# Kernel tuning notes

Hardware: AMD Instinct MI355X
Metric: run time of the kernel (lower is better)

Reference implementation:

```python
"""Hybrid streaming encoder trunk: one inference step for two request groups sharing weights.

Each of DEPTH layers:
  xn = RMSNorm(x)
  z  = xn @ W_in   (single combined projection; columns partitioned into
       [u_A | v_A | B | C | h | gate_A | gate_B])
  Mixer A (gMLP spatial gating, 128-position chunks, GMLP_GROUPS head groups):
       u, v = GELU(u_A), LayerNorm(GELU(v_A));  a = u * (tril(W_s[g]) v + b_s[g])
  Mixer B (short gated convolution): bconv = B * causal_depthwise_conv3(C * h)
  merge: m = sigmoid(gate_A) * (a @ W_pA) + sigmoid(gate_B) * (bconv @ W_pB)
  x = x + m @ W_o
  x = x + SwiGLU(RMSNorm(x))
Final RMSNorm.

Inputs:
  x_prompt   (BATCH, SEQ, D_MODEL)         first SEQ frames of new streams (positions 0..SEQ-1)
  x_sample   (DEC_BATCH, DEC_SEQ, D_MODEL) next frames of running streams (positions PAST_LEN..)
  state_conv (DEPTH, DEC_BATCH, CONV_WIDTH-1, WIDTH_B)  last 2 conv-input rows (C*h) per layer
  weights (see setup_inputs)
Outputs (tuple):
  y_prompt          (BATCH, SEQ, D_MODEL)
  y_sample          (DEC_BATCH, DEC_SEQ, D_MODEL)
  new_conv_prompt   (DEPTH, BATCH, CONV_WIDTH-1, WIDTH_B)       conv state left by the prompt group
  new_conv_sample   (DEPTH, DEC_BATCH, CONV_WIDTH-1, WIDTH_B)   updated conv state of the sample group
  new_gmlp_v_sample (DEPTH, DEC_BATCH, DEC_SEQ, WIDTH_A)        v rows of the new (partial) gMLP chunk
"""
import jax, jax.numpy as jnp
from jax import lax
import numpy as np

D_MODEL = 1024
BATCH = 32
SEQ = 2048
DEPTH = 4
DEC_BATCH = 32
DEC_SEQ = 32

GMLP_CHUNK = 128
GMLP_GROUPS = 8
WIDTH_A = D_MODEL
GMLP_HEAD = WIDTH_A // GMLP_GROUPS
WIDTH_B = D_MODEL
CONV_WIDTH = 3
D_FF = ((8 * D_MODEL // 3 + 255) // 256) * 256
EPS = 1e-6
SPLITS = (WIDTH_A, WIDTH_A, WIDTH_B, WIDTH_B, WIDTH_B, D_MODEL, D_MODEL)
IN_COLS = sum(SPLITS)
SPLIT_IDX = tuple(int(i) for i in np.cumsum(SPLITS)[:-1])


def rmsnorm(x, g):
    xf = x.astype(jnp.float32)
    r = lax.rsqrt(jnp.mean(xf * xf, axis=-1, keepdims=True) + EPS)
    return (xf * r).astype(x.dtype) * g


def layernorm(x, g, b):
    xf = x.astype(jnp.float32)
    mu = jnp.mean(xf, axis=-1, keepdims=True)
    var = jnp.mean(jnp.square(xf - mu), axis=-1, keepdims=True)
    return ((xf - mu) * lax.rsqrt(var + EPS)).astype(x.dtype) * g + b


def spatial_gate(v, w_s, b_s):
    """Causal per-group position mixing inside 128-position chunks.
    v: (B, L, WIDTH_A), chunks start at position 0 of v. w_s: (G, 128, 128), b_s: (G, 128)."""
    bsz, L, _ = v.shape
    n_chunks = -(-L // GMLP_CHUNK)
    pad = n_chunks * GMLP_CHUNK - L
    vp = jnp.pad(v, ((0, 0), (0, pad), (0, 0)))
    vr = vp.reshape(bsz, n_chunks, GMLP_CHUNK, GMLP_GROUPS, GMLP_HEAD)
    mask = jnp.tril(jnp.ones((GMLP_CHUNK, GMLP_CHUNK), dtype=bool))
    ws = jnp.where(mask[None], w_s, jnp.zeros_like(w_s))
    out = jnp.einsum('gij,bcjgd->bcigd', ws, vr) + b_s.T[None, None, :, :, None]
    return out.reshape(bsz, n_chunks * GMLP_CHUNK, WIDTH_A)[:, :L]


def mixer(xn, conv_prev, w_in, ln_g, ln_b, w_s, b_s, conv_w, w_pa, w_pb, w_o):
    """xn: (B, L, D); conv_prev: (B, 2, WIDTH_B). Returns (out, new conv rows, v rows)."""
    z = xn @ w_in
    u_a, v_a, bg, cg, hh, ga, gb = jnp.split(z, SPLIT_IDX, axis=-1)
    u = jax.nn.gelu(u_a, approximate=False)
    v = layernorm(jax.nn.gelu(v_a, approximate=False), ln_g, ln_b)
    a = u * spatial_gate(v, w_s, b_s)
    L = xn.shape[1]
    xc = jnp.concatenate([conv_prev, cg * hh], axis=1)
    conv = conv_w[0] * xc[:, :L] + conv_w[1] * xc[:, 1:L + 1] + conv_w[2] * xc[:, 2:]
    bconv = bg * conv
    m = jax.nn.sigmoid(ga) * (a @ w_pa) + jax.nn.sigmoid(gb) * (bconv @ w_pb)
    return m @ w_o, xc[:, -(CONV_WIDTH - 1):], v


def swiglu(x, w_gate, w_up, w_down):
    return (jax.nn.silu(x @ w_gate) * (x @ w_up)) @ w_down


def trunk(x, conv_states, norm_mix, w_in, ln_g, ln_b, w_s, b_s, conv_w,
          w_pa, w_pb, w_o, norm_ffn, w_gate, w_up, w_down, norm_final):
    new_conv, new_v = [], []
    for l in range(DEPTH):
        mo, c_new, v_rows = mixer(rmsnorm(x, norm_mix[l]), conv_states[l], w_in[l], ln_g[l], ln_b[l],
                                  w_s[l], b_s[l], conv_w[l], w_pa[l], w_pb[l], w_o[l])
        x = x + mo
        x = x + swiglu(rmsnorm(x, norm_ffn[l]), w_gate[l], w_up[l], w_down[l])
        new_conv.append(c_new)
        new_v.append(v_rows)
    return rmsnorm(x, norm_final), jnp.stack(new_conv), jnp.stack(new_v)


def setup_inputs(seed: int = 0) -> dict:
    key = jax.random.key(seed)
    ks = jax.random.split(key, 20)
    f32 = jnp.float32
    def nrm(k, shape, scale):
        return jax.random.normal(k, shape, f32) * scale
    return {
        "x_prompt": nrm(ks[0], (BATCH, SEQ, D_MODEL), 1.0),
        "x_sample": nrm(ks[1], (DEC_BATCH, DEC_SEQ, D_MODEL), 1.0),
        "state_conv": nrm(ks[2], (DEPTH, DEC_BATCH, CONV_WIDTH - 1, WIDTH_B), 1.0),
        "norm_mix": 1.0 + nrm(ks[3], (DEPTH, D_MODEL), 0.02),
        "w_in": nrm(ks[4], (DEPTH, D_MODEL, IN_COLS), D_MODEL ** -0.5),
        "gmlp_ln_g": 1.0 + nrm(ks[5], (DEPTH, WIDTH_A), 0.02),
        "gmlp_ln_b": nrm(ks[6], (DEPTH, WIDTH_A), 0.02),
        "w_s": nrm(ks[7], (DEPTH, GMLP_GROUPS, GMLP_CHUNK, GMLP_CHUNK), GMLP_CHUNK ** -0.5),
        "b_s": 1.0 + nrm(ks[8], (DEPTH, GMLP_GROUPS, GMLP_CHUNK), 0.02),
        "conv_w": nrm(ks[9], (DEPTH, CONV_WIDTH, WIDTH_B), CONV_WIDTH ** -0.5),
        "w_pa": nrm(ks[10], (DEPTH, WIDTH_A, D_MODEL), WIDTH_A ** -0.5),
        "w_pb": nrm(ks[11], (DEPTH, WIDTH_B, D_MODEL), WIDTH_B ** -0.5),
        "w_o": nrm(ks[12], (DEPTH, D_MODEL, D_MODEL), 0.5 * D_MODEL ** -0.5),
        "norm_ffn": 1.0 + nrm(ks[13], (DEPTH, D_MODEL), 0.02),
        "w_gate": nrm(ks[14], (DEPTH, D_MODEL, D_FF), D_MODEL ** -0.5),
        "w_up": nrm(ks[15], (DEPTH, D_MODEL, D_FF), D_MODEL ** -0.5),
        "w_down": nrm(ks[16], (DEPTH, D_FF, D_MODEL), 0.5 * D_FF ** -0.5),
        "norm_final": 1.0 + nrm(ks[17], (D_MODEL,), 0.02),
    }


def reference(x_prompt, x_sample, state_conv, norm_mix, w_in, gmlp_ln_g, gmlp_ln_b, w_s, b_s,
              conv_w, w_pa, w_pb, w_o, norm_ffn, w_gate, w_up, w_down, norm_final):
    params = (norm_mix, w_in, gmlp_ln_g, gmlp_ln_b, w_s, b_s, conv_w,
              w_pa, w_pb, w_o, norm_ffn, w_gate, w_up, w_down, norm_final)
    zero_conv = jnp.zeros((DEPTH, x_prompt.shape[0], CONV_WIDTH - 1, WIDTH_B), dtype=x_prompt.dtype)
    y_prompt, new_conv_prompt, _ = trunk(x_prompt, zero_conv, *params)
    y_sample, new_conv_sample, new_gmlp_v_sample = trunk(x_sample, state_conv, *params)
    return (y_prompt, y_sample, new_conv_prompt, new_conv_sample, new_gmlp_v_sample)
```

## Files before the change

### kernel.hip

```cpp
#include <hip/hip_runtime.h>
#include <hip/hip_cooperative_groups.h>
#include <cstdio>
#include <cstdint>
namespace cg = cooperative_groups;

#ifndef PHASE_MASK
#define PHASE_MASK 511
#endif
#ifndef PROBE_DUP
#define PROBE_DUP 0
#endif
#ifndef MK_MULTI
#define MK_MULTI 0
#endif

constexpr int MP = 65536, MS = 1024, MT = MP + MS, DM = 1024, NL = 4, DFF = 2816, NIN = 7168;
constexpr float EPS = 1e-6f;
constexpr size_t OUT_YS = (size_t)MP * DM, OUT_NCP = OUT_YS + (size_t)MS * DM, OUT_NCS = OUT_NCP + (size_t)NL * 32 * 2 * DM, OUT_V = OUT_NCS + (size_t)NL * 32 * 2 * DM;
constexpr size_t OUT_TOTAL = OUT_V + (size_t)NL * 32 * 32 * DM;

constexpr size_t MiB = (size_t)1 << 20;
constexpr size_t WS_SSQM = 0, WS_SSQF = 5 * MiB, WS_LNS = 10 * MiB;
constexpr size_t WS_CTL = 20 * MiB, CTL_BYTES = 16384;
constexpr size_t WS_W = 24 * MiB;
// ... 10 lines not shown
#define PG8_LAS __attribute__((address_space(3)))
typedef unsigned short bf16_t;
typedef short bf16x8 __attribute__((ext_vector_type(8)));
typedef float f32x4 __attribute__((ext_vector_type(4)));
typedef float f32x2 __attribute__((ext_vector_type(2)));
typedef unsigned u32x4 __attribute__((ext_vector_type(4)));
typedef unsigned u32x2 __attribute__((ext_vector_type(2)));
constexpr int BM = 256, BK = 64, HALF = 128, HTB = HALF * BK * 2, STAGE_BYTES = 8 * HTB, NXCD = 8, WGM = 8;

__host__ __device__ __forceinline__ int lds_byte(int r, int c) { const int st = (r >> 4) * 2 + (c >> 5), rr = r & 15, cc = c & 31, ob = rr * 64 + cc * 2; return st * 1024 + (ob ^ (((ob >> 9) & 1) << 5)); }
__host__ __device__ __forceinline__ void stage_rc(int b, int& R, int& C) { const int st = b / 1024, sb = b % 1024, swz = sb ^ (((sb >> 9) & 1) << 5); R = (st >> 1) * 16 + swz / 64; C = (st & 1) * 32 + (swz % 64) / 2; }
__host__ __device__ __forceinline__ int perm32(int rho) { const int n = rho >> 4, i = rho & 15; return 8 * (i >> 2) + 4 * n + (i & 3); }

struct Unit { int pm, pn, half, rbase; };
struct Gemm { const bf16_t* A; const bf16_t* Bt; int M, N, K, lda, asplit_pn, asplit_off; };

struct StaticOrder {
    int nM, nN, nwg, G, c, ntot;
    __host__ __device__ void init(int M, int N, int G_, int c_) { nM = MP / BM; nN = N / BM; nwg = nM * nN; G = G_; c = c_; ntot = nwg + 2 * ((M / BM) - nM) * nN; }
    __host__ __device__ bool next(int i, Unit& u) const {
        const long L = (long)i * G + c; if (L >= ntot) return false;
        if (L >= nwg) { const int h = (int)L - nwg, hp = h / nN; u.pn = h - hp * nN; u.pm = nM + (hp >> 1); u.half = 1; u.rbase = u.pm * BM + (hp & 1) * HALF; return true; }
        int wgid = (int)L; { const int q = nwg / NXCD, r = nwg % NXCD, xcd = wgid % NXCD, off = wgid / NXCD; wgid = (xcd < r ? xcd * (q + 1) : r * (q + 1) + (xcd - r) * q) + off; }
        const int nig = WGM * nN, gid = wgid / nig, fm = gid * WGM, gsz = (nM - fm) < WGM ? (nM - fm) : WGM;
        u.pm = fm + ((wgid % nig) % gsz); u.pn = (wgid % nig) / gsz; u.half = 0; u.rbase = u.pm * BM; return true;
    }
    __device__ __forceinline__ void a_ready(const Unit&) const {}
    __device__ __forceinline__ void done(const Unit&) const {}
};

__host__ __device__ __forceinline__ size_t mt_off(int row, int col, int ncols) { return ((size_t)((row >> 4) * (ncols >> 5) + (col >> 5)) << 9) + (size_t)(((row & 15) << 5) + (col & 31)); }
__device__ __forceinline__ unsigned cvt_pk_bf16(float lo, float hi) { unsigned r; asm volatile("v_cvt_pk_bf16_f32 %0, %1, %2" : "=v"(r) : "v"(lo), "v"(hi)); return r; }
__device__ __forceinline__ float bf_lo(unsigned w) { return __uint_as_float(w << 16); }
__device__ __forceinline__ float bf_hi(unsigned w) { return __uint_as_float(w & 0xffff0000u); }
__device__ __forceinline__ f32x2 gelu_pk(f32x2 v) {
    const f32x2 av = __builtin_elementwise_abs(v), d = av * 0.2316418882f + 1.0f;
    f32x2 t; t.x = __builtin_amdgcn_rcpf(d.x); t.y = __builtin_amdgcn_rcpf(d.y);
    f32x2 q = t * 0.5307027145f + (-0.7265760135f); q = q * t + 0.7107068705f; q = q * t + (-0.142248368f); q = q * t + 0.127414796f; q = q * t;
    const f32x2 s = (v * v) * (-0.72134752044f);
    f32x2 e; e.x = __builtin_amdgcn_exp2f(s.x); e.y = __builtin_amdgcn_exp2f(s.y);
    const f32x2 m = v * (q * e), r = v - m;
    f32x2 o; o.x = v.x < 0.f ? m.x : r.x; o.y = v.y < 0.f ? m.y : r.y; return o;
}
__device__ __forceinline__ f32x4 gelu4(f32x4 v) { const f32x2 a = gelu_pk((f32x2){v[0], v[1]}), b = gelu_pk((f32x2){v[2], v[3]}); return (f32x4){a.x, a.y, b.x, b.y}; }
__device__ __forceinline__ float sigmoidf_(float x) { return __builtin_amdgcn_rcpf(1.0f + __builtin_amdgcn_exp2f(x * -1.44269504f)); }
__device__ __forceinline__ f32x4 sigmoid4(f32x4 v) { return (f32x4){sigmoidf_(v[0]), sigmoidf_(v[1]), sigmoidf_(v[2]), sigmoidf_(v[3])}; }
__device__ __forceinline__ u32x4 pack8(f32x4 v0, f32x4 v1) { u32x4 w; w.x = cvt_pk_bf16(v0[0], v0[1]); w.y = cvt_pk_bf16(v0[2], v0[3]); w.z = cvt_pk_bf16(v1[0], v1[1]); w.w = cvt_pk_bf16(v1[2], v1[3]); return w; }
__device__ __forceinline__ float rstd_of(const float* slots, int row) { const f32x4* s = (const f32x4*)(slots + (size_t)row * 16); const f32x4 t = (s[0] + s[1]) + (s[2] + s[3]);
    return __builtin_amdgcn_rsqf(((t[0] + t[1]) + (t[2] + t[3])) * (1.0f / 1024.0f) + EPS); }

__device__ __forceinline__ void wave_rstd(const float* slots, int rowbase, int lane, int fr, float (&rs)[2][4]) {
    float val[2];
    const f32x4* sa = (const f32x4*)(slots + (size_t)(rowbase + lane) * 16); const f32x4* sb = (const f32x4*)(slots + (size_t)(rowbase + HALF + lane) * 16);
    const f32x4 a0 = sa[0], a1 = sa[1], a2 = sa[2], a3 = sa[3], b0 = sb[0], b1 = sb[1], b2 = sb[2], b3 = sb[3];
    __builtin_amdgcn_sched_barrier(0);
    { const f32x4 t = (a0 + a1) + (a2 + a3); val[0] = __builtin_amdgcn_rsqf(((t[0] + t[1]) + (t[2] + t[3])) * (1.0f / 1024.0f) + EPS); }
    { const f32x4 t = (b0 + b1) + (b2 + b3); val[1] = __builtin_amdgcn_rsqf(((t[0] + t[1]) + (t[2] + t[3])) * (1.0f / 1024.0f) + EPS); }
#pragma unroll
    for (int ai = 0; ai < 2; ++ai)
#pragma unroll
        for (int m = 0; m < 4; ++m) rs[ai][m] = __shfl(val[ai], m * 16 + fr);
}
__device__ __forceinline__ f32x4 unpk_lo(u32x4 w) { return (f32x4){bf_lo(w[0]), bf_hi(w[0]), bf_lo(w[1]), bf_hi(w[1])}; }
__device__ __forceinline__ f32x4 unpk_hi(u32x4 w) { return (f32x4){bf_lo(w[2]), bf_hi(w[2]), bf_lo(w[3]), bf_hi(w[3])}; }

struct EpiA {
    static constexpr bool PERM = true, AFTER_DRAIN = false; static constexpr int NVM = 16;

    bf16_t* AB; bf16_t* GV; bf16_t* CH; const float* ssq; float* lns;
    __device__ __forceinline__ void operator()(const f32x4 (&acc)[2][2][4][2], const Unit& u, int wr, int wc, int fr, int fq) const {
        const int row0 = u.rbase + wr * 64 + fr, cw = wc * 32 + 8 * fq, pn = u.pn;
        float rsv[2][4]; wave_rstd(ssq, u.rbase + wr * 64, fr + 16 * fq, fr, rsv);
        if (pn < 4) {
#pragma unroll
            for (int ai = 0; ai < 2; ++ai)
#pragma unroll
                for (int m = 0; m < 4; ++m) { if (ai == 1 && u.half) continue; const int row = row0 + ai * HALF + m * 16; const float rs = rsv[ai][m]; bf16_t* rowp = AB + mt_off(row, pn * 256 + cw, 2048);
#pragma unroll
                    for (int bj = 0; bj < 2; ++bj) *(u32x4*)(rowp + bj * 4 * 512) = pack8(gelu4(acc[ai][bj][m][0] * rs), gelu4(acc[ai][bj][m][1] * rs)); }
        } else if (pn < 8) {
#pragma unroll
            for (int ai = 0; ai < 2; ++ai)
#pragma unroll
                for (int m = 0; m < 4; ++m) { if (ai == 1 && u.half) continue; const int row = row0 + ai * HALF + m * 16; const float rs = rsv[ai][m]; bf16_t* rowp = GV + (size_t)row * 1024 + (pn - 4) * 256 + cw;
                    float s = 0.f, q = 0.f;
#pragma unroll
                    for (int bj = 0; bj < 2; ++bj) { const u32x4 w = pack8(gelu4(acc[ai][bj][m][0] * rs), gelu4(acc[ai][bj][m][1] * rs)); *(u32x4*)(rowp + bj * HALF) = w;
#pragma unroll
                        for (int e = 0; e < 4; ++e) { const float a = bf_lo(w[e]), b = bf_hi(w[e]); s += a + b; q += a * a + b * b; } }
                    s += __shfl_xor(s, 16); s += __shfl_xor(s, 32); q += __shfl_xor(q, 16); q += __shfl_xor(q, 32);
                    if (fq == 0) *(f32x2*)(lns + ((size_t)row * 16 + (pn - 4) * 4 + wc) * 2) = (f32x2){s, q}; }
        } else if (pn < 12) {
#pragma unroll
            for (int ai = 0; ai < 2; ++ai)
#pragma unroll
                for (int m = 0; m < 4; ++m) { if (ai == 1 && u.half) continue; const int row = row0 + ai * HALF + m * 16; const float rs = rsv[ai][m]; bf16_t* rowp = AB + mt_off(row, 1024 + (pn - 8) * 256 + cw, 2048);
#pragma unroll
                    for (int bj = 0; bj < 2; ++bj) *(u32x4*)(rowp + bj * 4 * 512) = pack8(acc[ai][bj][m][0] * rs, acc[ai][bj][m][1] * rs); }
        } else {
#pragma unroll
            for (int ai = 0; ai < 2; ++ai)
#pragma unroll
                for (int m = 0; m < 4; ++m) { if (ai == 1 && u.half) continue; const int row = row0 + ai * HALF + m * 16; const float rs = rsv[ai][m]; const float rs2 = rs * rs;
                    *(u32x4*)(CH + (size_t)row * 1024 + (pn - 12) * 128 + cw) = pack8(acc[ai][0][m][0] * acc[ai][1][m][0] * rs2, acc[ai][0][m][1] * acc[ai][1][m][1] * rs2); }
        }
    }
};
struct EpiC {
    static constexpr bool PERM = true, AFTER_DRAIN = false; static constexpr int NVM = 16;

    bf16_t* T;
    __device__ __forceinline__ void operator()(const f32x4 (&acc)[2][2][4][2], const Unit& u, int wr, int wc, int fr, int fq) const {
        const int row0 = u.rbase + wr * 64 + fr, cw = u.pn * 256 + wc * 32 + 8 * fq;
#pragma unroll
        for (int ai = 0; ai < 2; ++ai)
#pragma unroll
            for (int m = 0; m < 4; ++m) { if (ai == 1 && u.half) continue; bf16_t* rowp = T + mt_off(row0 + ai * HALF + m * 16, cw, 2048);
#pragma unroll
                for (int bj = 0; bj < 2; ++bj) *(u32x4*)(rowp + bj * 4 * 512) = pack8(acc[ai][bj][m][0], acc[ai][bj][m][1]); }
    }
};
struct EpiD {
    static constexpr bool PERM = true, AFTER_DRAIN = false; static constexpr int NVM = 24;

    const bf16_t* T; bf16_t* MM; const float* ssq;
    __device__ __forceinline__ void operator()(const f32x4 (&acc)[2][2][4][2], const Unit& u, int wr, int wc, int fr, int fq) const {
        const int row0 = u.rbase + wr * 64 + fr, cw = u.pn * 128 + wc * 32 + 8 * fq;
        u32x4 tt[4][2];
#pragma unroll
        for (int m = 0; m < 4; ++m) { const bf16_t* tp = T + mt_off(row0 + m * 16, cw, 2048); tt[m][0] = *(const u32x4*)tp; tt[m][1] = *(const u32x4*)(tp + 32 * 512); }
        float rsv[2][4]; wave_rstd(ssq, u.rbase + wr * 64, fr + 16 * fq, fr, rsv);
#pragma unroll
        for (int ai = 0; ai < 2; ++ai) {
            if (ai == 1 && u.half) break;
            if (ai == 1) {
#pragma unroll
                for (int m = 0; m < 4; ++m) { const bf16_t* tp = T + mt_off(row0 + HALF + m * 16, cw, 2048); tt[m][0] = *(const u32x4*)tp; tt[m][1] = *(const u32x4*)(tp + 32 * 512); } }
#pragma unroll
            for (int m = 0; m < 4; ++m) { const int row = row0 + ai * HALF + m * 16; const float rs = rsv[ai][m];
                const u32x4 t1 = tt[m][0], t2 = tt[m][1];
                const f32x4 a0 = sigmoid4(acc[ai][0][m][0] * rs), a1 = sigmoid4(acc[ai][0][m][1] * rs), b0 = sigmoid4(acc[ai][1][m][0] * rs), b1 = sigmoid4(acc[ai][1][m][1] * rs);
                const f32x4 p0 = {bf_lo(t1[0]), bf_hi(t1[0]), bf_lo(t1[1]), bf_hi(t1[1])}, p1 = {bf_lo(t1[2]), bf_hi(t1[2]), bf_lo(t1[3]), bf_hi(t1[3])};
                const f32x4 q0 = {bf_lo(t2[0]), bf_hi(t2[0]), bf_lo(t2[1]), bf_hi(t2[1])}, q1 = {bf_lo(t2[2]), bf_hi(t2[2]), bf_lo(t2[3]), bf_hi(t2[3])};
                *(u32x4*)(MM + mt_off(row, cw, 1024)) = pack8(a0 * p0 + b0 * q0, a1 * p1 + b1 * q1); }
            asm volatile("" ::: "memory");
        }
    }
};
struct EpiRes {
    static constexpr bool PERM = true, AFTER_DRAIN = false; static constexpr int NVM = 24;

    bf16_t* xb; float* ssq;
    __device__ __forceinline__ void operator()(const f32x4 (&acc)[2][2][4][2], const Unit& u, int wr, int wc, int fr, int fq) const {
        const int row0 = u.rbase + wr * 64 + fr, cw = u.pn * BM + wc * 32 + 8 * fq;
#pragma unroll
        for (int ai = 0; ai < 2; ++ai) {
            if (ai == 1 && u.half) break;
            u32x4 xo[4][2];
#pragma unroll
            for (int m = 0; m < 4; ++m)
#pragma unroll
                for (int bj = 0; bj < 2; ++bj) xo[m][bj] = *(const u32x4*)(xb + mt_off(row0 + ai * HALF + m * 16, cw + bj * HALF, DM));
#pragma unroll
            for (int m = 0; m < 4; ++m) { const int row = row0 + ai * HALF + m * 16; float q = 0.f;
#pragma unroll
                for (int bj = 0; bj < 2; ++bj) { const u32x4 w = pack8(acc[ai][bj][m][0] + unpk_lo(xo[m][bj]), acc[ai][bj][m][1] + unpk_hi(xo[m][bj]));
                    *(u32x4*)(xb + mt_off(row, cw + bj * HALF, DM)) = w;
#pragma unroll
                    for (int e = 0; e < 4; ++e) { const float a = bf_lo(w[e]), b = bf_hi(w[e]); q += a * a + b * b; } }
                q += __shfl_xor(q, 16); q += __shfl_xor(q, 32);
                if (fq == 0) ssq[(size_t)row * 16 + u.pn * 4 + wc] = q; }
            asm volatile("" ::: "memory");
        }
    }
};
struct EpiF {
    static constexpr bool PERM = true, AFTER_DRAIN = false; static constexpr int NVM = 16;

    bf16_t* H; const float* ssq;
    __device__ __forceinline__ void operator()(const f32x4 (&acc)[2][2][4][2], const Unit& u, int wr, int wc, int fr, int fq) const {
        const int row0 = u.rbase + wr * 64 + fr, cw = u.pn * 128 + wc * 32 + 8 * fq;
        float rsv[2][4]; wave_rstd(ssq, u.rbase + wr * 64, fr + 16 * fq, fr, rsv);
#pragma unroll
        for (int ai = 0; ai < 2; ++ai)
#pragma unroll
            for (int m = 0; m < 4; ++m) { if (ai == 1 && u.half) continue; const int row = row0 + ai * HALF + m * 16; const float rs = rsv[ai][m];
                const f32x4 g0 = acc[ai][0][m][0] * rs, g1 = acc[ai][0][m][1] * rs, u0 = acc[ai][1][m][0] * rs, u1 = acc[ai][1][m][1] * rs;
// ... 148 lines not shown

__device__ __forceinline__ void transpose_tile(const float* __restrict__ src, int ld, int k0, int col0, const float* __restrict__ scale, bf16_t* __restrict__ dstbase, int n0, int K, float* t, int tid) {
    const int r = tid >> 4, c4 = tid & 15;
#pragma unroll
    for (int pass = 0; pass < 2; ++pass) { const int k = r + 32 * pass; const f32x4 v = *(const f32x4*)(src + (size_t)(k0 + k) * ld + col0 + 4 * c4); const float s = scale ? scale[k0 + k] : 1.0f;
        t[k * 65 + 4 * c4 + 0] = v[0] * s; t[k * 65 + 4 * c4 + 1] = v[1] * s; t[k * 65 + 4 * c4 + 2] = v[2] * s; t[k * 65 + 4 * c4 + 3] = v[3] * s; }
    __syncthreads();
    const int n = tid >> 3, kc = tid & 7; u32x4 w;
    w.x = cvt_pk_bf16(t[(8 * kc + 0) * 65 + n], t[(8 * kc + 1) * 65 + n]); w.y = cvt_pk_bf16(t[(8 * kc + 2) * 65 + n], t[(8 * kc + 3) * 65 + n]);
    w.z = cvt_pk_bf16(t[(8 * kc + 4) * 65 + n], t[(8 * kc + 5) * 65 + n]); w.w = cvt_pk_bf16(t[(8 * kc + 6) * 65 + n], t[(8 * kc + 7) * 65 + n]);
    const int nl = n0 + n, c5 = nl & 31, rho = 16 * ((c5 >> 2) & 1) + (((c5 >> 3) << 2) | (c5 & 3)), P = (nl & ~31) + rho;
    *(u32x4*)(dstbase + pg8::mt_off(P, k0 + 8 * kc, K)) = w;
    __syncthreads();
}
constexpr int IT_WIN = (NIN / 64) * 16, IT_WPAB = 32 * 16, IT_WO = 16 * 16, IT_WGU = (2 * DFF / 64) * 16, IT_WD = 16 * (DFF / 64), IT_LAYER = IT_WIN + IT_WPAB + IT_WO + IT_WGU + IT_WD;

__device__ __forceinline__ void p0_prologue(const Params& p, float* ldsf, int layer, int first, bool misc) {
    unsigned char* ws = p.ws;
    float* ssqm = (float*)(ws + WS_SSQM);
    int tid = threadIdx.x; asm volatile("" : "+v"(tid));
    const int G = gridDim.x, b = blockIdx.x;
    for (int it = b - first; it >= 0 && it < IT_LAYER; it += G - first) {
        const int l = layer; int r = it; unsigned char* lw = ws + WS_W + (size_t)l * LW_BYTES;
        if (r < IT_WIN) { const int ntile = r >> 4, kt = r & 15, n0 = ntile * 64; int col;
            if (n0 < 3072) col = n0; else if (n0 < 5120) { const int t = n0 - 3072; col = ((t & 128) ? 4096 : 3072) + (t >> 8) * 128 + (t & 127); } else { const int t = n0 - 5120; col = ((t & 128) ? 6144 : 5120) + (t >> 8) * 128 + (t & 127); }
            transpose_tile(p.w_in + (size_t)l * DM * NIN, NIN, kt * 64, col, p.norm_mix + l * DM, (bf16_t*)(lw + LW_WIN), n0, DM, ldsf, tid); continue; }
        r -= IT_WIN;
        if (r < IT_WPAB) { const int ntile = r >> 4, kt = r & 15, n0 = ntile * 64;
            const float* src = (n0 < 1024) ? p.w_pa + (size_t)l * DM * DM : p.w_pb + (size_t)l * DM * DM;
            transpose_tile(src, DM, kt * 64, n0 & 1023, nullptr, (bf16_t*)(lw + LW_WPAB), n0, DM, ldsf, tid); continue; }
        r -= IT_WPAB;
        if (r < IT_WO) { const int ntile = r >> 4, kt = r & 15, n0 = ntile * 64;
            transpose_tile(p.w_o + (size_t)l * DM * DM, DM, kt * 64, n0, nullptr, (bf16_t*)(lw + LW_WO), n0, DM, ldsf, tid); continue; }
        r -= IT_WO;
        if (r < IT_WGU) { const int ntile = r >> 4, kt = r & 15, n0 = ntile * 64;
            const float* src = ((n0 & 128) ? p.w_up : p.w_gate) + (size_t)l * DM * DFF; const int col = (n0 >> 8) * 128 + (n0 & 127);
            transpose_tile(src, DFF, kt * 64, col, p.norm_ffn + l * DM, (bf16_t*)(lw + LW_WGU), n0, DM, ldsf, tid); continue; }
        r -= IT_WGU;
        { const int ntile = r / (DFF / 64), kt = r % (DFF / 64), n0 = ntile * 64;
            transpose_tile(p.w_down + (size_t)l * DFF * DM, DM, kt * 64, n0, nullptr, (bf16_t*)(lw + LW_WD), n0, DFF, ldsf, tid); }
    }
    if (!misc) return;
    for (int i = b * 512 + tid; i < NL * 8 * 128 * 128; i += G * 512) {
        const int l = i >> 17, rem = i & 131071, ii = (rem >> 7) & 127, jj = rem & 127;
        const float* wsrc = p.w_s + (size_t)(i - rem);
        const int grp = rem >> 14;
        unsigned char* lw = ws + WS_W + (size_t)l * LW_BYTES;
        const float vp = (jj <= ii) ? p.w_s[i] : 0.f;
        const float vs = ((ii >> 5) == (jj >> 5) && (jj & 31) <= (ii & 31)) ? wsrc[grp * 16384 + (ii & 31) * 128 + (jj & 31)] : 0.f;
        ((bf16_t*)(lw + LW_WSP))[rem] = (bf16_t)(cvt_pk_bf16(vp, 0.f) & 0xffffu);
        ((bf16_t*)(lw + LW_WSS))[rem] = (bf16_t)(cvt_pk_bf16(vs, 0.f) & 0xffffu);
    }
    { const int wave = tid >> 6, lane = tid & 63; bf16_t* xb = (bf16_t*)(ws + WS_XB);
      for (int row = b * 8 + wave; row < MT; row += 2 * G * 8) {
          const int row2 = row + G * 8; const bool has2 = row2 < MT;
          const float* xr = (row < MP) ? p.x_prompt + (size_t)row * DM : p.x_sample + (size_t)(row - MP) * DM;
          const float* xr2 = has2 ? ((row2 < MP) ? p.x_prompt + (size_t)row2 * DM : p.x_sample + (size_t)(row2 - MP) * DM) : xr;
          f32x4 v[4], v2[4];
#pragma unroll
          for (int j = 0; j < 4; ++j) { v[j] = *(const f32x4*)(xr + 4 * (lane + 64 * j)); v2[j] = *(const f32x4*)(xr2 + 4 * (lane + 64 * j)); }
          float q = 0.f, q2 = 0.f;
#pragma unroll
          for (int j = 0; j < 4; ++j) { q += (v[j][0] * v[j][0] + v[j][1] * v[j][1]) + (v[j][2] * v[j][2] + v[j][3] * v[j][3]); q2 += (v2[j][0] * v2[j][0] + v2[j][1] * v2[j][1]) + (v2[j][2] * v2[j][2] + v2[j][3] * v2[j][3]);
              u32x2 w; w.x = cvt_pk_bf16(v[j][0], v[j][1]); w.y = cvt_pk_bf16(v[j][2], v[j][3]); *(u32x2*)(xb + pg8::mt_off(row, 4 * (lane + 64 * j), DM)) = w;
              if (has2) { u32x2 w2; w2.x = cvt_pk_bf16(v2[j][0], v2[j][1]); w2.y = cvt_pk_bf16(v2[j][2], v2[j][3]); *(u32x2*)(xb + pg8::mt_off(row2, 4 * (lane + 64 * j), DM)) = w2; } }
#pragma unroll
          for (int o = 32; o >= 1; o >>= 1) { q += __shfl_xor(q, o); q2 += __shfl_xor(q2, o); }
          if (lane < 4) { ((f32x4*)(ssqm + (size_t)row * 16))[lane] = (f32x4){lane == 0 ? q : 0.f, 0.f, 0.f, 0.f};
              if (has2) ((f32x4*)(ssqm + (size_t)row2 * 16))[lane] = (f32x4){lane == 0 ? q2 : 0.f, 0.f, 0.f, 0.f}; }
      } }
}

constexpr int VT_PITCH = 136;
__device__ __forceinline__ void gate_conv_phase(const Params& p, int l, unsigned char* lds) {
    unsigned char* ws = p.ws;
    const float* lns = (const float*)(ws + WS_LNS);
    bf16_t* AB = (bf16_t*)(ws + WS_AB); const bf16_t* GV = (const bf16_t*)(ws + WS_GV); const bf16_t* CH = (const bf16_t*)(ws + WS_CH);
    const unsigned char* lw = ws + WS_W + (size_t)l * LW_BYTES;
    bf16_t* vT = (bf16_t*)lds;
    float* mr = (float*)(lds + 128 * VT_PITCH * 2);
    int tid = threadIdx.x; asm volatile("" : "+v"(tid));
    const int lane = tid & 63, w = tid >> 6, fr = lane & 15, fq = lane >> 4;
    const int jg = tid >> 5, cq = tid & 31;
    const int ci = tid & 15;
    const int nks = (w >> 1) + 1;
    const int total = (MT / 128) * 8;
    int item = blockIdx.x; if (item >= total) return;
    const int g = item & 7, c0 = g * 128, irow = 16 * w + fr;
    const bf16_t* WsP = (const bf16_t*)(lw + LW_WSP) + g * 16384 + irow * 128 + 8 * fq;
    bf16x8 wf[4];
#pragma unroll
    for (int ks = 0; ks < 4; ++ks) wf[ks] = *(const bf16x8*)(WsP + 32 * ks);
    float bs = p.b_s[(l * 8 + g) * 128 + irow];
    const float* cwp = p.conv_w + (size_t)l * 3 * DM + c0 + 8 * ci;
    bool was_smp = false;
    f32x4 sl0, sl1; u32x2 gv[8]; u32x4 uu[4];
#define GC_LOAD(it) do { const int r0_ = ((it) >> 3) * 128; \
        const f32x4* sl_ = (const f32x4*)(lns + (size_t)(r0_ + (tid >> 2)) * 32 + (tid & 3) * 8); sl0 = sl_[0]; sl1 = sl_[1]; \
        _Pragma("unroll") for (int jj = 0; jj < 8; ++jj) gv[jj] = *(const u32x2*)(GV + (size_t)(r0_ + 8 * jg + jj) * DM + c0 + 4 * cq); } while (0)
#define GC_LOADU(it) do { const int r0_ = ((it) >> 3) * 128; \
        _Pragma("unroll") for (int pp = 0; pp < 4; ++pp) uu[pp] = *(const u32x4*)(AB + pg8::mt_off(r0_ + irow, c0 + 8 * fq, 2048) + 512 * pp); } while (0)
    GC_LOAD(item); GC_LOADU(item);
    for (;;) {
        const int ct = item >> 3, row0 = ct * 128; const bool smp = ct >= MP / 128;
        if (smp && !was_smp) {
            const bf16_t* WsS = (const bf16_t*)(lw + LW_WSS) + g * 16384 + irow * 128 + 8 * fq;
#pragma unroll
            for (int ks = 0; ks < 4; ++ks) wf[ks] = *(const bf16x8*)(WsS + 32 * ks);
            bs = p.b_s[(l * 8 + g) * 128 + (irow & 31)]; was_smp = true; }
        bf16_t* rowp = AB + pg8::mt_off(row0 + irow, c0 + 8 * fq, 2048);
        const f32x4 lg = *(const f32x4*)(p.ln_g + l * DM + c0 + 4 * cq), lb = *(const f32x4*)(p.ln_b + l * DM + c0 + 4 * cq);
        { float sm = (sl0[0] + sl0[2]) + (sl1[0] + sl1[2]), sq = (sl0[1] + sl0[3]) + (sl1[1] + sl1[3]);
          sm += __shfl_xor(sm, 1); sq += __shfl_xor(sq, 1); sm += __shfl_xor(sm, 2); sq += __shfl_xor(sq, 2);
          if ((tid & 3) == 0) { const float mean = sm * (1.0f / 1024.0f), var = sq * (1.0f / 1024.0f) - mean * mean; mr[2 * (tid >> 2)] = mean; mr[2 * (tid >> 2) + 1] = __builtin_amdgcn_rsqf(fmaxf(var, 0.f) + EPS); } }
        __syncthreads();
        { float v[8][4];
#pragma unroll
          for (int jj = 0; jj < 8; ++jj) { const float mean = mr[2 * (8 * jg + jj)], rstd = mr[2 * (8 * jg + jj) + 1];
              v[jj][0] = (bf_lo(gv[jj].x) - mean) * rstd * lg[0] + lb[0]; v[jj][1] = (bf_hi(gv[jj].x) - mean) * rstd * lg[1] + lb[1];
              v[jj][2] = (bf_lo(gv[jj].y) - mean) * rstd * lg[2] + lb[2]; v[jj][3] = (bf_hi(gv[jj].y) - mean) * rstd * lg[3] + lb[3];
              if (smp) *(f32x4*)(p.out + OUT_V + ((size_t)l * MS + (row0 + 8 * jg + jj - MP)) * DM + c0 + 4 * cq) = (f32x4){v[jj][0], v[jj][1], v[jj][2], v[jj][3]}; }
#pragma unroll
          for (int e = 0; e < 4; ++e) { u32x4 wv; wv.x = cvt_pk_bf16(v[0][e], v[1][e]); wv.y = cvt_pk_bf16(v[2][e], v[3][e]); wv.z = cvt_pk_bf16(v[4][e], v[5][e]); wv.w = cvt_pk_bf16(v[6][e], v[7][e]);
              *(u32x4*)(vT + (4 * cq + e) * VT_PITCH + 8 * jg) = wv; } }
        u32x4 ch0[4], ch1[4], ch2[4], bg[4];
#pragma unroll
        for (int vv = 0; vv < 4; ++vv) { const int i = (tid >> 4) + 32 * vv, row = row0 + i, c = c0 + 8 * ci; const int pos = smp ? ((row - MP) & 31) : (row & 2047);
            const u32x4 z4 = {0u, 0u, 0u, 0u};
            ch0[vv] = *(const u32x4*)(CH + (size_t)row * DM + c);
            ch1[vv] = (pos >= 1) ? *(const u32x4*)(CH + (size_t)(row - 1) * DM + c) : z4;
            ch2[vv] = (pos >= 2) ? *(const u32x4*)(CH + (size_t)(row - 2) * DM + c) : z4;
            bg[vv] = *(const u32x4*)(AB + pg8::mt_off(row, 1024 + c, 2048)); }
        const int nitem = item + (int)gridDim.x; const bool has_next = nitem < total;
        if (has_next) GC_LOAD(nitem);
        __syncthreads();
        { f32x4 acc[8];
#pragma unroll
          for (int dt = 0; dt < 8; ++dt) acc[dt] = (f32x4){0.f, 0.f, 0.f, 0.f};
#pragma unroll
          for (int ks = 0; ks < 4; ++ks) if (ks < nks) {
#pragma unroll
              for (int dt = 0; dt < 8; ++dt) { const int d = 32 * (dt >> 1) + 8 * (fr >> 2) + 4 * (dt & 1) + (fr & 3);
                  const bf16x8 vf = *(const bf16x8*)(vT + d * VT_PITCH + 32 * ks + 8 * fq);
                  acc[dt] = __builtin_amdgcn_mfma_f32_16x16x32_bf16(vf, wf[ks], acc[dt], 0, 0, 0); } }
#pragma unroll
          for (int pp = 0; pp < 4; ++pp) { const f32x4 s0 = acc[2 * pp] + bs, s1 = acc[2 * pp + 1] + bs;
              const f32x4 u0 = {bf_lo(uu[pp][0]), bf_hi(uu[pp][0]), bf_lo(uu[pp][1]), bf_hi(uu[pp][1])}, u1 = {bf_lo(uu[pp][2]), bf_hi(uu[pp][2]), bf_lo(uu[pp][3]), bf_hi(uu[pp][3])};
              *(u32x4*)(rowp + 512 * pp) = pg8::pack8(u0 * s0, u1 * s1); } }
        if (has_next) GC_LOADU(nitem);
        const f32x4 w0a = *(const f32x4*)(cwp), w0b = *(const f32x4*)(cwp + 4), w1a = *(const f32x4*)(cwp + DM), w1b = *(const f32x4*)(cwp + DM + 4), w2a = *(const f32x4*)(cwp + 2 * DM), w2b = *(const f32x4*)(cwp + 2 * DM + 4);
#pragma unroll
        for (int vv = 0; vv < 4; ++vv) { const int i = (tid >> 4) + 32 * vv, row = row0 + i, c = c0 + 8 * ci; const int pos = smp ? ((row - MP) & 31) : (row & 2047);
            float f0[8], f1[8], f2[8], o[8];
#pragma unroll
            for (int e = 0; e < 4; ++e) { f0[2 * e] = bf_lo(ch0[vv][e]); f0[2 * e + 1] = bf_hi(ch0[vv][e]); f1[2 * e] = bf_lo(ch1[vv][e]); f1[2 * e + 1] = bf_hi(ch1[vv][e]); f2[2 * e] = bf_lo(ch2[vv][e]); f2[2 * e + 1] = bf_hi(ch2[vv][e]); }
            if (smp && pos < 2) { const int sq = (row - MP) >> 5; const float* stp = p.state_conv + ((size_t)(l * 32 + sq) * 2) * DM + c;
                if (pos == 0) { const f32x4 a = *(const f32x4*)(stp + DM), bq = *(const f32x4*)(stp + DM + 4); f1[0] = a[0]; f1[1] = a[1]; f1[2] = a[2]; f1[3] = a[3]; f1[4] = bq[0]; f1[5] = bq[1]; f1[6] = bq[2]; f1[7] = bq[3]; }
                { const float* s2 = stp + (pos == 0 ? 0 : DM); const f32x4 a = *(const f32x4*)(s2), bq = *(const f32x4*)(s2 + 4); f2[0] = a[0]; f2[1] = a[1]; f2[2] = a[2]; f2[3] = a[3]; f2[4] = bq[0]; f2[5] = bq[1]; f2[6] = bq[2]; f2[7] = bq[3]; } }
#pragma unroll
            for (int e = 0; e < 4; ++e) { o[e] = w0a[e] * f2[e] + w1a[e] * f1[e] + w2a[e] * f0[e]; o[4 + e] = w0b[e] * f2[4 + e] + w1b[e] * f1[4 + e] + w2b[e] * f0[4 + e]; }
            u32x4 ov;
#pragma unroll
            for (int e = 0; e < 4; ++e) ov[e] = cvt_pk_bf16(o[2 * e] * bf_lo(bg[vv][e]), o[2 * e + 1] * bf_hi(bg[vv][e]));
            *(u32x4*)(AB + pg8::mt_off(row, 1024 + c, 2048)) = ov;
            const int lastpos = smp ? 31 : 2047;
            if (pos >= lastpos - 1) { float* op = smp ? p.out + OUT_NCS + (((size_t)l * 32 + ((row - MP) >> 5)) * 2 + (pos - (lastpos - 1))) * DM + c
                                                      : p.out + OUT_NCP + (((size_t)l * 32 + (row >> 11)) * 2 + (pos - (lastpos - 1))) * DM + c;
                *(f32x4*)op = (f32x4){f0[0], f0[1], f0[2], f0[3]}; *(f32x4*)(op + 4) = (f32x4){f0[4], f0[5], f0[6], f0[7]}; } }
        __syncthreads();
        if (!has_next) break;
        item = nitem;
    }
#undef GC_LOAD
#undef GC_LOADU
}

__device__ __forceinline__ void final_norm_phase(const Params& p) {
    const float* __restrict__ ssq = (const float*)(p.ws + WS_SSQM); const bf16_t* __restrict__ xb = (const bf16_t*)(p.ws + WS_XB); float* __restrict__ out = p.out;
    const size_t n8 = (size_t)MT * DM / 8;
    int tid = threadIdx.x; asm volatile("" : "+v"(tid));
    const size_t stride = (size_t)gridDim.x * 512;
    const int c = (tid & 127) * 8;
    const f32x4 g0 = *(const f32x4*)(p.norm_final + c), g1 = *(const f32x4*)(p.norm_final + c + 4);
    for (size_t i = (size_t)blockIdx.x * 512 + tid; i < n8; i += 4 * stride) {
        u32x4 w[4]; f32x4 s0[4], s1[4], s2[4], s3[4];
#pragma unroll
        for (int k = 0; k < 4; ++k) { const size_t ii = i + k * stride; if (ii < n8) { w[k] = *(const u32x4*)(xb + pg8::mt_off((int)(ii >> 7), c, DM)); const f32x4* s = (const f32x4*)(ssq + (ii >> 7) * 16); s0[k] = s[0]; s1[k] = s[1]; s2[k] = s[2]; s3[k] = s[3]; } }
#pragma unroll
        for (int k = 0; k < 4; ++k) { const size_t ii = i + k * stride; if (ii < n8) { const f32x4 t = (s0[k] + s1[k]) + (s2[k] + s3[k]);
            const float rs = __builtin_amdgcn_rsqf(((t[0] + t[1]) + (t[2] + t[3])) * (1.0f / 1024.0f) + EPS);
            ((f32x4*)out)[2 * ii] = pg8::unpk_lo(w[k]) * rs * g0; ((f32x4*)out)[2 * ii + 1] = pg8::unpk_hi(w[k]) * rs * g1; } }
    }
}

#define LAS __attribute__((address_space(3)))
#define XB_TMO      128
#define XB_XCNT(j)  (256  + 64 * (j))
#define XB_XSUB(j)  (1280 + 64 * (j))
#define XB_XGEN(j)  (2304 + 64 * (j))
#define XB_TOP      3328
#define XB_TOPGEN   3392
#define XCD_BAR_WORDS 3456
#define XB_SPIN_CAP (1u << 18)

__device__ __forceinline__ unsigned xb_ld(unsigned* p)              { return __hip_atomic_load(p, __ATOMIC_RELAXED, __HIP_MEMORY_SCOPE_AGENT); }
__device__ __forceinline__ unsigned xb_add(unsigned* p, unsigned v) { return __hip_atomic_fetch_add(p, v, __ATOMIC_RELAXED, __HIP_MEMORY_SCOPE_AGENT); }
__device__ __forceinline__ unsigned xb_xcc_id() { return (unsigned)__builtin_amdgcn_s_getreg((3 << 11) | 20) & 0xFu; }
#define XB_SPIN(cond, bar) do { unsigned _sp = 0; while (cond) { __builtin_amdgcn_s_sleep(1); \
    if ((++_sp & 255u) == 0u) { if (xb_ld(&(bar)[XB_TMO])) break; if (_sp > XB_SPIN_CAP) { atomicAdd(&(bar)[XB_TMO], 1u); break; } } } } while (0)

struct XcdBarrier {
    unsigned* bar; unsigned x;
    volatile LAS unsigned* st;
};

__device__ __forceinline__ XcdBarrier xcd_barrier_post(unsigned* bar, volatile LAS unsigned* st) {
    XcdBarrier b; b.bar = bar; b.x = xb_xcc_id(); b.st = st;
    if (threadIdx.x == 0) (void)xb_add(&bar[XB_XCNT(b.x)], 1u);
    return b;
}
__device__ __forceinline__ void xcd_barrier_complete(unsigned* bar, unsigned x, unsigned& nloc, unsigned& nx) {
    const unsigned G = gridDim.x * gridDim.y * gridDim.z;
    unsigned sum, cnt, mine, sp = 0u;
    for (;;) {
        sum = 0u; cnt = 0u; mine = 0u;
#pragma unroll
        for (unsigned j = 0; j < 16; ++j) { const unsigned c = xb_ld(&bar[XB_XCNT(j)]); sum += c; cnt += (c > 0u) ? 1u : 0u; mine = (j == x) ? c : mine; }
        if (sum == G) break;
        __builtin_amdgcn_s_sleep(1);
        if ((++sp & 255u) == 0u) { if (xb_ld(&bar[XB_TMO])) break; if (sp > XB_SPIN_CAP) { atomicAdd(&bar[XB_TMO], 1u); break; } }
    }
    nloc = mine > 0u ? mine : 1u; nx = cnt > 0u ? cnt : 1u;
}

__device__ __forceinline__ void xcd_barrier(const XcdBarrier& b) {
// ... 118 lines not shown
```

Baseline: 10.89 ms.

## Store GV and CH in tiled layout and drop cross-item prefetch in gate_conv

The gMLP v-branch buffer (GV) and the conv input buffer (CH) are now written in the same tiled mt_off layout already used for AB, and the gate/conv phase reads them with that layout. The conv loop remaps thread-to-row/column assignment so each thread walks tile-contiguous memory, using precomputed offsets for the previous rows. The software prefetch of the next item's loads is removed; loads now happen at the top of each iteration. This trades load latency hiding for better memory coalescing and locality across the buffers.

```diff
diff --git a/kernel.hip b/kernel.hip
--- a/kernel.hip
+++ b/kernel.hip
@@ -116,10 +116,10 @@
 #pragma unroll
             for (int ai = 0; ai < 2; ++ai)
 #pragma unroll
-                for (int m = 0; m < 4; ++m) { if (ai == 1 && u.half) continue; const int row = row0 + ai * HALF + m * 16; const float rs = rsv[ai][m]; bf16_t* rowp = GV + (size_t)row * 1024 + (pn - 4) * 256 + cw;
+                for (int m = 0; m < 4; ++m) { if (ai == 1 && u.half) continue; const int row = row0 + ai * HALF + m * 16; const float rs = rsv[ai][m]; bf16_t* rowp = GV + mt_off(row, (pn - 4) * 256 + cw, 1024);
                     float s = 0.f, q = 0.f;
 #pragma unroll
-                    for (int bj = 0; bj < 2; ++bj) { const u32x4 w = pack8(gelu4(acc[ai][bj][m][0] * rs), gelu4(acc[ai][bj][m][1] * rs)); *(u32x4*)(rowp + bj * HALF) = w;
+                    for (int bj = 0; bj < 2; ++bj) { const u32x4 w = pack8(gelu4(acc[ai][bj][m][0] * rs), gelu4(acc[ai][bj][m][1] * rs)); *(u32x4*)(rowp + bj * 4 * 512) = w;
 #pragma unroll
                         for (int e = 0; e < 4; ++e) { const float a = bf_lo(w[e]), b = bf_hi(w[e]); s += a + b; q += a * a + b * b; } }
                     s += __shfl_xor(s, 16); s += __shfl_xor(s, 32); q += __shfl_xor(q, 16); q += __shfl_xor(q, 32);
@@ -136,7 +136,7 @@
             for (int ai = 0; ai < 2; ++ai)
 #pragma unroll
                 for (int m = 0; m < 4; ++m) { if (ai == 1 && u.half) continue; const int row = row0 + ai * HALF + m * 16; const float rs = rsv[ai][m]; const float rs2 = rs * rs;
-                    *(u32x4*)(CH + (size_t)row * 1024 + (pn - 12) * 128 + cw) = pack8(acc[ai][0][m][0] * acc[ai][1][m][0] * rs2, acc[ai][0][m][1] * acc[ai][1][m][1] * rs2); }
+                    *(u32x4*)(CH + mt_off(row, (pn - 12) * 128 + cw, 1024)) = pack8(acc[ai][0][m][0] * acc[ai][1][m][0] * rs2, acc[ai][0][m][1] * acc[ai][1][m][1] * rs2); }
         }
     }
 };
@@ -451,7 +451,7 @@
     int tid = threadIdx.x; asm volatile("" : "+v"(tid));
     const int lane = tid & 63, w = tid >> 6, fr = lane & 15, fq = lane >> 4;
     const int jg = tid >> 5, cq = tid & 31;
-    const int ci = tid & 15;
+    const int col8 = ((tid >> 6) & 3) * 32 + (lane & 3) * 8;
     const int nks = (w >> 1) + 1;
     const int total = (MT / 128) * 8;
     int item = blockIdx.x; if (item >= total) return;
@@ -461,17 +461,17 @@
 #pragma unroll
     for (int ks = 0; ks < 4; ++ks) wf[ks] = *(const bf16x8*)(WsP + 32 * ks);
     float bs = p.b_s[(l * 8 + g) * 128 + irow];
-    const float* cwp = p.conv_w + (size_t)l * 3 * DM + c0 + 8 * ci;
+    const float* cwp = p.conv_w + (size_t)l * 3 * DM + c0 + col8;
     bool was_smp = false;
     f32x4 sl0, sl1; u32x2 gv[8]; u32x4 uu[4];
 #define GC_LOAD(it) do { const int r0_ = ((it) >> 3) * 128; \
         const f32x4* sl_ = (const f32x4*)(lns + (size_t)(r0_ + (tid >> 2)) * 32 + (tid & 3) * 8); sl0 = sl_[0]; sl1 = sl_[1]; \
-        _Pragma("unroll") for (int jj = 0; jj < 8; ++jj) gv[jj] = *(const u32x2*)(GV + (size_t)(r0_ + 8 * jg + jj) * DM + c0 + 4 * cq); } while (0)
+        _Pragma("unroll") for (int jj = 0; jj < 8; ++jj) gv[jj] = *(const u32x2*)(GV + pg8::mt_off(r0_ + 8 * jg + jj, c0 + 4 * cq, DM)); } while (0)
 #define GC_LOADU(it) do { const int r0_ = ((it) >> 3) * 128; \
         _Pragma("unroll") for (int pp = 0; pp < 4; ++pp) uu[pp] = *(const u32x4*)(AB + pg8::mt_off(r0_ + irow, c0 + 8 * fq, 2048) + 512 * pp); } while (0)
-    GC_LOAD(item); GC_LOADU(item);
     for (;;) {
         const int ct = item >> 3, row0 = ct * 128; const bool smp = ct >= MP / 128;
+        GC_LOAD(item); GC_LOADU(item);
         if (smp && !was_smp) {
             const bf16_t* WsS = (const bf16_t*)(lw + LW_WSS) + g * 16384 + irow * 128 + 8 * fq;
 #pragma unroll
@@ -493,15 +493,18 @@
           for (int e = 0; e < 4; ++e) { u32x4 wv; wv.x = cvt_pk_bf16(v[0][e], v[1][e]); wv.y = cvt_pk_bf16(v[2][e], v[3][e]); wv.z = cvt_pk_bf16(v[4][e], v[5][e]); wv.w = cvt_pk_bf16(v[6][e], v[7][e]);
               *(u32x4*)(vT + (4 * cq + e) * VT_PITCH + 8 * jg) = wv; } }
         u32x4 ch0[4], ch1[4], ch2[4], bg[4];
-#pragma unroll
-        for (int vv = 0; vv < 4; ++vv) { const int i = (tid >> 4) + 32 * vv, row = row0 + i, c = c0 + 8 * ci; const int pos = smp ? ((row - MP) & 31) : (row & 2047);
+        const int i0 = ((w >> 2) << 4) + (lane >> 2);
+        const bf16_t* chb = CH + pg8::mt_off(row0 + i0, c0 + col8, DM); const bf16_t* bgl = AB + pg8::mt_off(row0 + i0, 1024 + c0 + col8, 2048);
+        const int d1 = ((lane >> 2) >= 1) ? 32 : ((DM >> 5) * 512 - 15 * 32), d2 = ((lane >> 2) >= 2) ? 64 : ((DM >> 5) * 512 - 14 * 32);
+#pragma unroll
+        for (int vv = 0; vv < 4; ++vv) { const int i = (((w >> 2) + 2 * vv) << 4) + (lane >> 2), row = row0 + i, c = c0 + col8; const int pos = smp ? ((row - MP) & 31) : (row & 2047);
             const u32x4 z4 = {0u, 0u, 0u, 0u};
-            ch0[vv] = *(const u32x4*)(CH + (size_t)row * DM + c);
-            ch1[vv] = (pos >= 1) ? *(const u32x4*)(CH + (size_t)(row - 1) * DM + c) : z4;
-            ch2[vv] = (pos >= 2) ? *(const u32x4*)(CH + (size_t)(row - 2) * DM + c) : z4;
-            bg[vv] = *(const u32x4*)(AB + pg8::mt_off(row, 1024 + c, 2048)); }
+            const bf16_t* chp = chb + (size_t)vv * (2 * (DM >> 5) * 512);
+            ch0[vv] = *(const u32x4*)chp;
+            ch1[vv] = (pos >= 1) ? *(const u32x4*)(chp - d1) : z4;
+            ch2[vv] = (pos >= 2) ? *(const u32x4*)(chp - d2) : z4;
+            bg[vv] = *(const u32x4*)(bgl + (size_t)vv * (2 * 64 * 512)); (void)c; }
         const int nitem = item + (int)gridDim.x; const bool has_next = nitem < total;
-        if (has_next) GC_LOAD(nitem);
         __syncthreads();
         { f32x4 acc[8];
 #pragma unroll
@@ -516,10 +519,9 @@
           for (int pp = 0; pp < 4; ++pp) { const f32x4 s0 = acc[2 * pp] + bs, s1 = acc[2 * pp + 1] + bs;
               const f32x4 u0 = {bf_lo(uu[pp][0]), bf_hi(uu[pp][0]), bf_lo(uu[pp][1]), bf_hi(uu[pp][1])}, u1 = {bf_lo(uu[pp][2]), bf_hi(uu[pp][2]), bf_lo(uu[pp][3]), bf_hi(uu[pp][3])};
               *(u32x4*)(rowp + 512 * pp) = pg8::pack8(u0 * s0, u1 * s1); } }
-        if (has_next) GC_LOADU(nitem);
         const f32x4 w0a = *(const f32x4*)(cwp), w0b = *(const f32x4*)(cwp + 4), w1a = *(const f32x4*)(cwp + DM), w1b = *(const f32x4*)(cwp + DM + 4), w2a = *(const f32x4*)(cwp + 2 * DM), w2b = *(const f32x4*)(cwp + 2 * DM + 4);
 #pragma unroll
-        for (int vv = 0; vv < 4; ++vv) { const int i = (tid >> 4) + 32 * vv, row = row0 + i, c = c0 + 8 * ci; const int pos = smp ? ((row - MP) & 31) : (row & 2047);
+        for (int vv = 0; vv < 4; ++vv) { const int i = (((w >> 2) + 2 * vv) << 4) + (lane >> 2), row = row0 + i, c = c0 + col8; const int pos = smp ? ((row - MP) & 31) : (row & 2047);
             float f0[8], f1[8], f2[8], o[8];
 #pragma unroll
             for (int e = 0; e < 4; ++e) { f0[2 * e] = bf_lo(ch0[vv][e]); f0[2 * e + 1] = bf_hi(ch0[vv][e]); f1[2 * e] = bf_lo(ch1[vv][e]); f1[2 * e + 1] = bf_hi(ch1[vv][e]); f2[2 * e] = bf_lo(ch2[vv][e]); f2[2 * e + 1] = bf_hi(ch2[vv][e]); }
```

Result: no change. 10.82 ms (-0.7%).
